# Kernel optimization log

Hardware: AMD Instinct MI355X
Metric: run time of the kernel (lower is better)

The kernel has to match this reference:

```python
"""Hybrid parallel-branch decoder trunk (2 layers), conditioned on a per-sequence vector.

Each layer (pre-RMSNorm, adaLN shift/scale/gate from c on every sub-layer):
  x = x + 1/2 * (1+g1) * SwiGLU(mod1(RMSNorm(x)))                      # macaron half-step FFN #1
  h = mod2(RMSNorm(x)); one combined projection h @ w_in -> columns for
      [RG-LRU x | RG-LRU gelu gate | stick-breaking qkv | FoX qkv | FoX forget logits | 3 merge gates]
      A: causal depthwise conv(4) -> RG-LRU scan, times gelu gate      (1024 ch, 16 blocks)
      B: stick-breaking attention, strictly causal, no softmax / no PE (8 heads x 64)
      C: forgetting attention (softmax + cumulative log-forget bias)    (8 heads x 64)
      each branch projected to D_MODEL, merged by per-channel sigmoid gates, then w_o
  x = x + (1+g2) * mixer_out
  x = x + 1/2 * (1+g3) * SwiGLU(mod3(RMSNorm(x)))                      # macaron half-step FFN #2
Final: RMSNorm with adaLN shift/scale from c.
Inputs: x (BATCH, SEQ, D_MODEL) f32, c (BATCH, D_MODEL) f32, per-layer weights stacked on a leading DEPTH axis.
Output: (BATCH, SEQ, D_MODEL).
"""
import jax, jax.numpy as jnp
from jax import lax
import numpy as np

D_MODEL = 1024
BATCH = 16
SEQ = 2048
DEPTH = 2

RG_WIDTH = 1024
RG_BLOCKS = 16
RG_BLOCK_DIM = RG_WIDTH // RG_BLOCKS
CONV_WIDTH = 4
RG_C = 8.0
SB_HEADS = 8
SB_HEAD_DIM = 64
SB_WIDTH = SB_HEADS * SB_HEAD_DIM
FOX_HEADS = 8
FOX_HEAD_DIM = 64
FOX_WIDTH = FOX_HEADS * FOX_HEAD_DIM
N_BRANCHES = 3
D_FF = 2816
Q_BLOCK = 128
N_SUBLAYERS = 3
EPS = 1e-6
IN_SIZES = (RG_WIDTH, RG_WIDTH, 3 * SB_WIDTH, 3 * FOX_WIDTH, FOX_HEADS, N_BRANCHES * D_MODEL)
N_IN = sum(IN_SIZES)


def _rmsnorm(x, gain):
    x32 = x.astype(jnp.float32)
    y = x32 * lax.rsqrt(jnp.mean(x32 * x32, axis=-1, keepdims=True) + EPS)
    return y.astype(x.dtype) * gain


def _modulate(h, shift, scale):
    return h * (1.0 + scale[:, None, :]) + shift[:, None, :]


def _swiglu(h, w1, w3, w2):
    return (jax.nn.silu(h @ w1) * (h @ w3)) @ w2


def _causal_depthwise_conv(x, w, b):
    y = lax.conv_general_dilated(
        x, w[:, None, :].astype(x.dtype), window_strides=(1,), padding=[(CONV_WIDTH - 1, 0)],
        dimension_numbers=('NWC', 'WIO', 'NWC'), feature_group_count=x.shape[-1])
    return y + b


def _block_diag(x, w, b):
    bsz, slen, _ = x.shape
    xb = x.reshape(bsz, slen, RG_BLOCKS, RG_BLOCK_DIM)
    return jnp.einsum('bsnd,nde->bsne', xb, w).reshape(bsz, slen, RG_WIDTH) + b


def _rg_lru(x, w_a, b_a, w_x, b_x, lam):
    x32 = x.astype(jnp.float32)
    r = jax.nn.sigmoid(_block_diag(x, w_a, b_a).astype(jnp.float32))
    i = jax.nn.sigmoid(_block_diag(x, w_x, b_x).astype(jnp.float32))
    log_a = -RG_C * r * jax.nn.softplus(-lam.astype(jnp.float32))
    a = jnp.exp(log_a)
    u = jnp.sqrt(-jnp.expm1(2.0 * log_a)) * (i * x32)

    def combine(left, right):
        a_l, b_l = left
        a_r, b_r = right
        return a_l * a_r, a_r * b_l + b_r

    _, h = lax.associative_scan(combine, (a, u), axis=1)
    return h.astype(x.dtype)


def _split_qkv(t, n_heads, head_dim):
    bsz, slen, _ = t.shape
    t = t.reshape(bsz, slen, 3, n_heads, head_dim).transpose(2, 0, 3, 1, 4)
    return t[0], t[1], t[2]


def _merge_heads(o):
    bsz, nh, slen, hd = o.shape
    return o.transpose(0, 2, 1, 3).reshape(bsz, slen, nh * hd)


def _stick_breaking_attention(q, k, v):
    slen, hd = q.shape[2], q.shape[3]
    scale = hd ** -0.5
    outs = []
    for blk in range(slen // Q_BLOCK):
        q0, q1 = blk * Q_BLOCK, (blk + 1) * Q_BLOCK
        z = jnp.einsum('bhqd,bhkd->bhqk', q[:, :, q0:q1], k[:, :, :q1],
                       preferred_element_type=jnp.float32) * scale
        t_idx = q0 + jnp.arange(Q_BLOCK)[:, None]
        s_idx = jnp.arange(q1)[None, :]
        strict = s_idx < t_idx
        log_keep = jnp.where(strict, jax.nn.log_sigmoid(-z), 0.0)
        suffix = lax.cumsum(log_keep, axis=3, reverse=True) - log_keep
        w = jnp.where(strict, jnp.exp(jax.nn.log_sigmoid(z) + suffix), 0.0)
        outs.append(jnp.einsum('bhqk,bhkd->bhqd', w.astype(v.dtype), v[:, :, :q1]))
    return jnp.concatenate(outs, axis=2)


def _forgetting_attention(q, k, v, log_f):
    slen, hd = q.shape[2], q.shape[3]
    scale = hd ** -0.5
    cum = lax.cumsum(log_f, axis=2)
    outs = []
    for blk in range(slen // Q_BLOCK):
        q0, q1 = blk * Q_BLOCK, (blk + 1) * Q_BLOCK
        z = jnp.einsum('bhqd,bhkd->bhqk', q[:, :, q0:q1], k[:, :, :q1],
                       preferred_element_type=jnp.float32) * scale
        z = z + cum[:, :, q0:q1, None] - cum[:, :, None, :q1]
        causal = jnp.arange(q1)[None, :] <= (q0 + jnp.arange(Q_BLOCK)[:, None])
        p = jax.nn.softmax(jnp.where(causal, z, -jnp.inf), axis=-1)
        outs.append(jnp.einsum('bhqk,bhkd->bhqd', p.astype(v.dtype), v[:, :, :q1]))
    return jnp.concatenate(outs, axis=2)


def _hybrid_mixer(h, w_in, conv_w, conv_b, rg_wa, rg_ba, rg_wx, rg_bx, rg_lam, fox_bf, merge_b,
                  w_rg, w_sb, w_fox, w_o):
    bsz, slen, _ = h.shape
    proj = h @ w_in
    cuts = np.cumsum(IN_SIZES)[:-1].tolist()
    rg_x, rg_gate, sb_qkv, fox_qkv, fox_f, merge = jnp.split(proj, cuts, axis=-1)
    xa = _causal_depthwise_conv(rg_x, conv_w, conv_b)
    ya = jax.nn.gelu(rg_gate) * _rg_lru(xa, rg_wa, rg_ba, rg_wx, rg_bx, rg_lam)
    q_b, k_b, v_b = _split_qkv(sb_qkv, SB_HEADS, SB_HEAD_DIM)
    yb = _merge_heads(_stick_breaking_attention(q_b, k_b, v_b))
    q_c, k_c, v_c = _split_qkv(fox_qkv, FOX_HEADS, FOX_HEAD_DIM)
    log_f = jax.nn.log_sigmoid((fox_f + fox_bf).astype(jnp.float32)).transpose(0, 2, 1)
    yc = _merge_heads(_forgetting_attention(q_c, k_c, v_c, log_f))
    g = jax.nn.sigmoid(merge + merge_b).reshape(bsz, slen, N_BRANCHES, D_MODEL)
    mixed = g[:, :, 0] * (ya @ w_rg) + g[:, :, 1] * (yb @ w_sb) + g[:, :, 2] * (yc @ w_fox)
    return mixed @ w_o


def setup_inputs(seed: int = 0) -> dict:
    key = jax.random.key(seed)
    ks = jax.random.split(key, 32)
    f32 = jnp.float32
    L, D = DEPTH, D_MODEL

    def nrm(k, shape, fan_in, mult=1.0):
        return jax.random.normal(k, shape, f32) * (mult * fan_in ** -0.5)

    def gain(k, shape):
        return 1.0 + 0.01 * jax.random.normal(k, shape, f32)

    def small(k, shape):
        return 0.01 * jax.random.normal(k, shape, f32)

    a_c = jax.random.uniform(ks[12], (L, RG_WIDTH), f32, 0.9, 0.999)
    a = a_c ** (1.0 / RG_C)
    rg_lam = jnp.log(a) - jnp.log1p(-a)
    return {
        "x": jax.random.normal(ks[0], (BATCH, SEQ, D), f32),
        "c": jax.random.normal(ks[1], (BATCH, D), f32),
        "ffn1_norm": gain(ks[2], (L, D)),
        "ffn1_w1": nrm(ks[3], (L, D, D_FF), D),
        "ffn1_w3": nrm(ks[4], (L, D, D_FF), D),
        "ffn1_w2": nrm(ks[5], (L, D_FF, D), D_FF),
        "mix_norm": gain(ks[6], (L, D)),
        "w_in": nrm(ks[7], (L, D, N_IN), D),
        "conv_w": nrm(ks[8], (L, CONV_WIDTH, RG_WIDTH), CONV_WIDTH),
        "conv_b": small(ks[9], (L, RG_WIDTH)),
        "rg_wa": nrm(ks[10], (L, RG_BLOCKS, RG_BLOCK_DIM, RG_BLOCK_DIM), RG_BLOCK_DIM),
        "rg_ba": small(ks[11], (L, RG_WIDTH)),
        "rg_wx": nrm(ks[13], (L, RG_BLOCKS, RG_BLOCK_DIM, RG_BLOCK_DIM), RG_BLOCK_DIM),
        "rg_bx": small(ks[14], (L, RG_WIDTH)),
        "rg_lam": rg_lam,
        "fox_bf": jax.random.uniform(ks[15], (L, FOX_HEADS), f32, 2.0, 5.0),
        "merge_b": small(ks[16], (L, N_BRANCHES * D)),
        "w_rg": nrm(ks[17], (L, RG_WIDTH, D), RG_WIDTH),
        "w_sb": nrm(ks[18], (L, SB_WIDTH, D), SB_WIDTH),
        "w_fox": nrm(ks[19], (L, FOX_WIDTH, D), FOX_WIDTH),
        "w_o": nrm(ks[20], (L, D, D), D),
        "ffn2_norm": gain(ks[21], (L, D)),
        "ffn2_w1": nrm(ks[22], (L, D, D_FF), D),
        "ffn2_w3": nrm(ks[23], (L, D, D_FF), D),
        "ffn2_w2": nrm(ks[24], (L, D_FF, D), D_FF),
        "ada_w": nrm(ks[25], (L, D, N_SUBLAYERS * 3 * D), D, 0.1),
        "ada_b": small(ks[26], (L, N_SUBLAYERS * 3 * D)),
        "final_norm": gain(ks[27], (D,)),
        "final_ada_w": nrm(ks[28], (D, 2 * D), D, 0.1),
        "final_ada_b": small(ks[29], (2 * D,)),
    }


def reference(x, c, ffn1_norm, ffn1_w1, ffn1_w3, ffn1_w2, mix_norm, w_in, conv_w, conv_b,
              rg_wa, rg_ba, rg_wx, rg_bx, rg_lam, fox_bf, merge_b, w_rg, w_sb, w_fox, w_o,
              ffn2_norm, ffn2_w1, ffn2_w3, ffn2_w2, ada_w, ada_b, final_norm, final_ada_w,
              final_ada_b):
    bsz = x.shape[0]
    c_act = jax.nn.silu(c)
    for l in range(DEPTH):
        mod = (c_act @ ada_w[l] + ada_b[l]).reshape(bsz, N_SUBLAYERS, 3, D_MODEL)
        h = _modulate(_rmsnorm(x, ffn1_norm[l]), mod[:, 0, 0], mod[:, 0, 1])
        x = x + 0.5 * (1.0 + mod[:, 0, 2])[:, None, :] * _swiglu(h, ffn1_w1[l], ffn1_w3[l], ffn1_w2[l])
        h = _modulate(_rmsnorm(x, mix_norm[l]), mod[:, 1, 0], mod[:, 1, 1])
        y = _hybrid_mixer(h, w_in[l], conv_w[l], conv_b[l], rg_wa[l], rg_ba[l], rg_wx[l], rg_bx[l],
                          rg_lam[l], fox_bf[l], merge_b[l], w_rg[l], w_sb[l], w_fox[l], w_o[l])
        x = x + (1.0 + mod[:, 1, 2])[:, None, :] * y
        h = _modulate(_rmsnorm(x, ffn2_norm[l]), mod[:, 2, 0], mod[:, 2, 1])
        x = x + 0.5 * (1.0 + mod[:, 2, 2])[:, None, :] * _swiglu(h, ffn2_w1[l], ffn2_w3[l], ffn2_w2[l])
    fm = (c_act @ final_ada_w + final_ada_b).reshape(bsz, 2, D_MODEL)
    return _modulate(_rmsnorm(x, final_norm), fm[:, 0], fm[:, 1])
```

## Files before the change

### kernel.hip

```cpp
#include <hip/hip_runtime.h>
#include <hip/hip_cooperative_groups.h>
#include <cstdio>
#include <cstdint>
namespace cg = cooperative_groups;
#ifndef SKIPM
#define SKIPM 0
#endif
#define RUN(bit) (fwd != 0 || !((SKIPM) >> (bit) & 1))
#ifndef REPM
#define REPM 0
#endif
#define REP(bit) (((REPM) >> (bit)) & 1)

#define LAS __attribute__((address_space(3)))
#define DI __device__ __forceinline__
typedef unsigned short bf16_t;
typedef short bf16x8 __attribute__((ext_vector_type(8)));
typedef short s16x4 __attribute__((ext_vector_type(4)));
typedef float f32x4 __attribute__((ext_vector_type(4)));
typedef float f32x16 __attribute__((ext_vector_type(16)));
typedef unsigned u32x4 __attribute__((ext_vector_type(4)));
typedef unsigned u32x2 __attribute__((ext_vector_type(2)));

constexpr int NB = 16, SEQ = 2048, DM = 1024, DFF = 2816, M = NB * SEQ, PP = 5120  , NADA = 9216;
constexpr int NWAVES = 8, NTHR = 512;
constexpr float EPS = 1e-6f;
constexpr float LOG2E = 1.4426950408889634f;
constexpr float C2 = 0.125f * LOG2E;
constexpr size_t MiB = 1u << 20;
constexpr size_t WS_MOD = 1 * MiB;
constexpr size_t WS_FM = WS_MOD + (size_t)2 * NB * NADA * 4;
constexpr size_t WS_LOGF = 3 * MiB;
constexpr size_t WS_GSCR = 4 * MiB;
constexpr size_t WS_WUP1 = 36 * MiB;
constexpr size_t WS_WDN1 = 47 * MiB;
constexpr size_t WS_WUP2 = 53 * MiB;
constexpr size_t WS_WDN2 = 64 * MiB;
constexpr size_t WS_WIN = 70 * MiB;
constexpr size_t WS_WG = 80 * MiB;
constexpr size_t WS_WM = 86 * MiB;
constexpr size_t WS_WO = 90 * MiB;
constexpr size_t WS_XB = 92 * MiB;
constexpr size_t WS_DLAST = 332 * MiB;
constexpr size_t WS_PROJ = 156 * MiB;
constexpr size_t WS_HID = 156 * MiB;
constexpr size_t WS_END = 476 * MiB;
constexpr int LDS_BYTES = 147456;

struct Params { const float* in[30]; float* out; unsigned char* ws; };
typedef const __attribute__((address_space(4))) Params* KP;
__device__ __forceinline__ KP kparams() { KP q = (KP)__builtin_amdgcn_kernarg_segment_ptr(); asm volatile("" : "+s"(q)); return q; }

DI unsigned cvtpk(float lo, float hi) { typedef float f2 __attribute__((ext_vector_type(2))); typedef __bf16 b2 __attribute__((ext_vector_type(2))); f2 v = {lo, hi}; b2 b = __builtin_convertvector(v, b2); return __builtin_bit_cast(unsigned, b); }
DI float bf_lo(unsigned w) { return __uint_as_float(w << 16); }
DI float bf_hi(unsigned w) { return __uint_as_float(w & 0xffff0000u); }
DI float bf1(bf16_t v) { return __uint_as_float(((unsigned)v) << 16); }
DI bf16_t f2bf(float f) { return (bf16_t)(cvtpk(f, 0.f) & 0xffffu); }
DI float fexp2(float x) { return __builtin_amdgcn_exp2f(x); }
DI float flog2(float x) { return __builtin_amdgcn_logf(x); }
DI float frcp(float x) { return __builtin_amdgcn_rcpf(x); }
DI float sigmoidf(float v) { return frcp(1.f + fexp2(-v * LOG2E)); }
DI int opaque_tid() { int t = threadIdx.x; asm volatile("" : "+v"(t)); return t; }
DI float wave_sum(float v) {
#pragma unroll
    for (int o = 1; o < 64; o <<= 1) v += __shfl_xor(v, o);
    return v;
}
#define MFMA32(a, b, c) __builtin_amdgcn_mfma_f32_32x32x16_bf16((a), (b), (c), 0, 0, 0)
#define MFMA16(a, b, c) __builtin_amdgcn_mfma_f32_16x16x32_bf16((a), (b), (c), 0, 0, 0)

namespace pg8 {
constexpr int BM = 256, BK = 64, HALF = 128, HTB = HALF * BK * 2, STAGE_BYTES = 8 * HTB, NXCD = 8, WGM = 8;
DI int lds_byte(int r, int c) { const int st = (r >> 4) * 2 + (c >> 5), rr = r & 15, cc = c & 31, ob = rr * 64 + cc * 2; return st * 1024 + (ob ^ (((ob >> 9) & 1) << 5)); }
DI void stage_rc(int b, int& R, int& C) { const int st = b / 1024, sb = b % 1024, swz = sb ^ (((sb >> 9) & 1) << 5); R = (st >> 1) * 16 + swz / 64; C = (st & 1) * 32 + (swz % 64) / 2; }
DI int perm32(int rho) { const int n = rho >> 4, i = rho & 15; return 8 * (i >> 2) + 4 * n + (i & 3); }

enum { MODE_SWIGLU = 0, MODE_RESID = 1, MODE_PROJ = 2, MODE_GATE = 3, MODE_BRANCH = 4 };
struct Unit { const char* A; const char* B; unsigned lda, ldb; int nt, mode, pm, pn, aux; };
struct EpiCtx { bf16_t* hid; bf16_t* proj; bf16_t* hbuf; const float* mod; const float* merge_b; bf16_t* gscr; int dry; };

DI void tile_of(int L, int nM, int nN, int& pm, int& pn) {
    const int nwg = nM * nN; int wgid = L;
    { const int q = nwg / NXCD, r = nwg % NXCD, xcd = wgid % NXCD, off = wgid / NXCD; wgid = (xcd < r ? xcd * (q + 1) : r * (q + 1) + (xcd - r) * q) + off; }
    const int nig = WGM * nN, gid = wgid / nig, fm = gid * WGM, gsz = (nM - fm) < WGM ? (nM - fm) : WGM;
    pm = fm + ((wgid % nig) % gsz); pn = (wgid % nig) / gsz;
}

struct Sched {
    int kind, G, c, sub;
    const char *A0, *B0, *A1, *B1;
    DI bool next(int i, Unit& u) const {
        if (kind == 0) { const long L = (long)i * G + c; if (L >= 128 * 22) return false; tile_of((int)L, 128, 22, u.pm, u.pn);
            u.lda = 2048u; u.ldb = 2048u; u.A = A0 + (size_t)u.pm * 256 * 2048; u.B = B0 + (size_t)u.pn * 256 * 2048; u.nt = 16; u.mode = MODE_SWIGLU; u.aux = 0; return true; }
        if (kind == 1) { const long L = (long)i * G + c; if (L >= 128 * 4) return false; tile_of((int)L, 128, 4, u.pm, u.pn);
            u.lda = 5632u; u.ldb = 5632u; u.A = A0 + (size_t)u.pm * 256 * 5632; u.B = B0 + (size_t)u.pn * 256 * 5632; u.nt = 44; u.mode = MODE_RESID; u.aux = sub; return true; }
        if (kind == 2) { const long L = (long)i * G + c; if (L >= 128 * 20) return false; tile_of((int)L, 128, 20, u.pm, u.pn);
            u.lda = 2048u; u.ldb = 2048u; u.A = A0 + (size_t)u.pm * 256 * 2048; u.B = B0 + (size_t)u.pn * 256 * 2048; u.nt = 16; u.mode = MODE_PROJ; u.aux = 0; return true; }
        if (kind == 3) { if (i != 0) return false; tile_of(c, 128, 4, u.pm, u.pn); const int j = sub; u.aux = j;
            u.lda = 2048u; u.ldb = 2048u; u.A = A0 + (size_t)u.pm * 256 * 2048; u.B = B0 + (size_t)(j * 1024 + u.pn * 256) * 2048; u.nt = 16; u.mode = MODE_GATE; return true; }
        if (kind == 5) { if (i != 0) return false; tile_of(c, 128, 4, u.pm, u.pn); const int j = sub; u.aux = j;
// ... 29 lines not shown
#pragma unroll
                for (int bj = 0; bj < 2; ++bj) { const f32x4 v0 = acc[ai][bj][m][0], v1 = acc[ai][bj][m][1];
                    u32x4 w; w.x = cvtpk(v0[0], v0[1]); w.y = cvtpk(v0[2], v0[3]); w.z = cvtpk(v1[0], v1[1]); w.w = cvtpk(v1[2], v1[3]);
                    *(u32x4*)(rowp + bj * HALF) = w; }
            }
    } else if (u.mode == MODE_PROJ) {
        const float sc = (u.pn == 8 || u.pn == 9 || u.pn == 14 || u.pn == 15) ? C2 : 1.0f;
#pragma unroll
        for (int ai = 0; ai < 2; ++ai)
#pragma unroll
            for (int m = 0; m < 4; ++m) {
                bf16_t* rowp = E.proj + (size_t)(row0 + ai * HALF + m * 16) * PP + u.pn * BM + colw;
#pragma unroll
                for (int bj = 0; bj < 2; ++bj) { const f32x4 v0 = acc[ai][bj][m][0] * sc, v1 = acc[ai][bj][m][1] * sc;
                    u32x4 w; w.x = cvtpk(v0[0], v0[1]); w.y = cvtpk(v0[2], v0[3]); w.z = cvtpk(v1[0], v1[1]); w.w = cvtpk(v1[2], v1[3]);
                    *(u32x4*)(rowp + bj * HALF) = w; }
            }
    } else if (u.mode == MODE_GATE) {
        const float* bp = E.merge_b + u.aux * 1024 + u.pn * BM + colw;
        f32x4 bv[2][2];
#pragma unroll
        for (int bj = 0; bj < 2; ++bj)
#pragma unroll
            for (int n = 0; n < 2; ++n) bv[bj][n] = *(const f32x4*)(bp + bj * HALF + 4 * n);
#pragma unroll
        for (int ai = 0; ai < 2; ++ai)
#pragma unroll
            for (int m = 0; m < 4; ++m)
#pragma unroll
                for (int bj = 0; bj < 2; ++bj) { float o[8];
#pragma unroll
                    for (int n = 0; n < 2; ++n)
#pragma unroll
                        for (int e = 0; e < 4; ++e) o[4 * n + e] = sigmoidf(acc[ai][bj][m][n][e] + bv[bj][n][e]);
                    u32x4 w; w.x = cvtpk(o[0], o[1]); w.y = cvtpk(o[2], o[3]); w.z = cvtpk(o[4], o[5]); w.w = cvtpk(o[6], o[7]);
                    *(u32x4*)(E.gscr + ((size_t)(((ai * 4 + m) * 2 + bj) * NTHR) + tid) * 8) = w; }
    } else {
        const float dm = (E.dry && u.aux != 0) ? 0.0f : 1.0f;
#pragma unroll
        for (int ai = 0; ai < 2; ++ai)
#pragma unroll
            for (int m = 0; m < 4; ++m) {
                bf16_t* rowp = E.proj + (size_t)(row0 + ai * HALF + m * 16) * PP + u.pn * BM + colw;
#pragma unroll
                for (int bj = 0; bj < 2; ++bj) {
                    const u32x4 g = *(const u32x4*)(E.gscr + ((size_t)(((ai * 4 + m) * 2 + bj) * NTHR) + tid) * 8);
                    float o[8];
                    o[0] = dm * bf_lo(g.x) * acc[ai][bj][m][0][0]; o[1] = dm * bf_hi(g.x) * acc[ai][bj][m][0][1]; o[2] = dm * bf_lo(g.y) * acc[ai][bj][m][0][2]; o[3] = dm * bf_hi(g.y) * acc[ai][bj][m][0][3];
                    o[4] = dm * bf_lo(g.z) * acc[ai][bj][m][1][0]; o[5] = dm * bf_hi(g.z) * acc[ai][bj][m][1][1]; o[6] = dm * bf_lo(g.w) * acc[ai][bj][m][1][2]; o[7] = dm * bf_hi(g.w) * acc[ai][bj][m][1][3];
                    if (u.aux != 0) { const u32x4 q = *(const u32x4*)(rowp + bj * HALF);
                        o[0] += bf_lo(q.x); o[1] += bf_hi(q.x); o[2] += bf_lo(q.y); o[3] += bf_hi(q.y); o[4] += bf_lo(q.z); o[5] += bf_hi(q.z); o[6] += bf_lo(q.w); o[7] += bf_hi(q.w); }
                    u32x4 w; w.x = cvtpk(o[0], o[1]); w.y = cvtpk(o[2], o[3]); w.z = cvtpk(o[4], o[5]); w.w = cvtpk(o[6], o[7]);
                    *(u32x4*)(rowp + bj * HALF) = w; }
                if (m & 1) asm volatile("" ::: "memory");
            }
    }
}

DI void gemm_phase(LAS unsigned char* lds, const Sched& S, const EpiCtx& E) {
    const int tid = opaque_tid(), wid = __builtin_amdgcn_readfirstlane(tid >> 6), lane = tid & 63, wr = wid >> 2, wc = wid & 3, fr = lane & 15, fq = lane >> 4;
    int R0, C0; stage_rc(tid * 16, R0, C0);
    const int Rb0 = (R0 & ~31) + perm32(R0 & 31);
    const size_t kstep = (size_t)(BK * 2);
    const unsigned ldsw = (unsigned)wid * 1024u;
    const int aoff = lds_byte(wr * 64 + fr, fq * 8), boff = lds_byte(wc * 32 + fr, fq * 8);
#define PG8_SA(b, h) (((b) * 2 + (h)) * HTB)
#define PG8_SB(b, h) ((4 + (b) * 2 + (h)) * HTB)
#define PG8_STAGE(bufoff, gbase, v0, ld) do { \
        __builtin_amdgcn_global_load_lds((const unsigned*)((const char*)(gbase) + (v0)), (LAS unsigned*)(lds + (bufoff) + ldsw), 16, 0, 0); \
        __builtin_amdgcn_global_load_lds((const unsigned*)((const char*)(gbase) + (size_t)(ld) * 64 + (v0)), (LAS unsigned*)(lds + (bufoff) + ldsw + 8192), 16, 0, 0); } while (0)
#define PG8_LDA(dst, b, h) do { _Pragma("unroll") for (int m = 0; m < 4; ++m) _Pragma("unroll") for (int k = 0; k < 2; ++k) dst[m][k] = *(const LAS bf16x8*)(lds + PG8_SA(b, h) + aoff + m * 2048 + k * 1024); } while (0)
#define PG8_LDB(dst, b, h) do { _Pragma("unroll") for (int n = 0; n < 2; ++n) _Pragma("unroll") for (int k = 0; k < 2; ++k) dst[n][k] = *(const LAS bf16x8*)(lds + PG8_SB(b, h) + boff + n * 2048 + k * 1024); } while (0)
#define PG8_MMA(ai, bj, At, Bt) do { __builtin_amdgcn_s_setprio(1); _Pragma("unroll") for (int m = 0; m < 4; ++m) _Pragma("unroll") for (int n = 0; n < 2; ++n) _Pragma("unroll") for (int k = 0; k < 2; ++k) \
        acc[ai][bj][m][n] = __builtin_amdgcn_mfma_f32_16x16x32_bf16(Bt[n][k], At[m][k], acc[ai][bj][m][n], 0, 0, 0); __builtin_amdgcn_s_setprio(0); } while (0)
#define PG8_WAIT_V(n) asm volatile("s_waitcnt vmcnt(" #n ")" ::: "memory")
#define PG8_WAIT_L(n) asm volatile("s_waitcnt lgkmcnt(" #n ")" ::: "memory")
#define PG8_BAR __builtin_amdgcn_s_barrier()
#define PG8_SCHED __builtin_amdgcn_sched_barrier(0)
    Unit cur, nxt; int ui = 0;
    if (!S.next(0, cur)) return;
    f32x4 acc[2][2][4][2];
#pragma unroll
    for (int a = 0; a < 2; ++a)
#pragma unroll
        for (int b = 0; b < 2; ++b)
#pragma unroll
            for (int m = 0; m < 4; ++m)
#pragma unroll
                for (int n = 0; n < 2; ++n) acc[a][b][m][n] = (f32x4){0.f, 0.f, 0.f, 0.f};
    bf16x8 At[4][2], B0[2][2], B1[2][2];
    const char* cA = cur.A; const char* cB = cur.B;
    unsigned vA0 = (unsigned)R0 * cur.lda + (unsigned)C0 * 2u, vB0 = (unsigned)Rb0 * cur.ldb + (unsigned)C0 * 2u;
    unsigned lA = cur.lda, lB = cur.ldb;
    size_t hA = (size_t)HALF * cur.lda, hB = (size_t)HALF * cur.ldb;
    PG8_STAGE(PG8_SB(0, 0), cB, vB0, lB); PG8_STAGE(PG8_SB(0, 1), cB + hB, vB0, lB); PG8_STAGE(PG8_SA(0, 0), cA, vA0, lA); PG8_STAGE(PG8_SA(0, 1), cA + hA, vA0, lA);
    if (wr == 1) PG8_BAR;
    PG8_WAIT_V(2); PG8_BAR;
    PG8_STAGE(PG8_SB(1, 0), cB + kstep, vB0, lB); PG8_STAGE(PG8_SA(1, 0), cA + kstep, vA0, lA); PG8_STAGE(PG8_SB(1, 1), cB + hB + kstep, vB0, lB);
    PG8_WAIT_V(6); PG8_BAR;
    for (;;) {
        const bool has_next = S.next(ui + 1, nxt);
        const char* nA = has_next ? nxt.A : cA; const char* nB = has_next ? nxt.B : cB;
        const unsigned nlda = has_next ? nxt.lda : cur.lda, nldb = has_next ? nxt.ldb : cur.ldb;
        const unsigned nvA0 = (unsigned)R0 * nlda + (unsigned)C0 * 2u, nvB0 = (unsigned)Rb0 * nldb + (unsigned)C0 * 2u;
        const size_t nhA = (size_t)HALF * nlda, nhB = (size_t)HALF * nldb;
        const int nt = cur.nt;
        for (int t = 0; t < nt; t += 2) {
// ... 192 lines not shown
#pragma unroll
            for (int j = 0; j < 4; ++j) t += (v[i][j][0] * v[i][j][0] + v[i][j][1] * v[i][j][1]) + (v[i][j][2] * v[i][j][2] + v[i][j][3] * v[i][j][3]);
            ss[i] = t; }
        if (mode == 1 || (dsub >= 0 && mode != 3)) {
#pragma unroll
            for (int i = 0; i < RPW; ++i)
#pragma unroll
                for (int j = 0; j < 4; ++j) { u32x2 w; w.x = cvtpk(v[i][j][0], v[i][j][1]); w.y = cvtpk(v[i][j][2], v[i][j][3]); __builtin_nontemporal_store(w, (u32x2*)(xb + (size_t)(m0 + i) * DM + 4 * lane + 256 * j)); }
        }
#pragma unroll
        for (int o = 1; o < 64; o <<= 1) {
#pragma unroll
            for (int i = 0; i < RPW; ++i) ss[i] += __shfl_xor(ss[i], o);
        }
#pragma unroll
        for (int i = 0; i < RPW; ++i) {
            const int m = m0 + i;
            const float r = 1.0f / sqrtf(ss[i] * (1.0f / DM) + EPS);
            f32x4 hv[4];
#pragma unroll
            for (int j = 0; j < 4; ++j) hv[j] = (v[i][j] * r) * sc[j] + sh[j];
            if (mode == 3) {
#pragma unroll
                for (int j = 0; j < 4; ++j) *(f32x4*)(p->out + (size_t)m * DM + 4 * lane + 256 * j) = hv[j];
            } else {
#pragma unroll
                for (int j = 0; j < 4; ++j) { u32x2 w; w.x = cvtpk(hv[j][0], hv[j][1]); w.y = cvtpk(hv[j][2], hv[j][3]); *(u32x2*)(hout + (size_t)m * DM + 4 * lane + 256 * j) = w; }
            }
            if (mode == 2) {
                float d[8];
                const LAS float* wq = wfT + 4 * lane; asm volatile("" : "+v"(wq));
#pragma unroll
                for (int jj = 0; jj < 8; ++jj) { float s = 0.f;
#pragma unroll
                    for (int j = 0; j < 4; ++j) { const f32x4 w = *(const LAS f32x4*)(wq + jj * 1024 + 256 * j); s += (hv[j][0] * w[0] + hv[j][1] * w[1]) + (hv[j][2] * w[2] + hv[j][3] * w[3]); }
                    d[jj] = s; }
#pragma unroll
                for (int o = 1; o < 64; o <<= 1) {
#pragma unroll
                    for (int jj = 0; jj < 8; ++jj) d[jj] += __shfl_xor(d[jj], o);
                }
                if (lane < 8) { float dv = d[0];
#pragma unroll
                    for (int jj = 1; jj < 8; ++jj) dv = (lane == jj) ? d[jj] : dv;
                    const float z = dv + p->in[15][l * 8 + lane];
                    const float ls = -(fmaxf(-z, 0.f) + log1pf(__expf(-fabsf(z))));
                    ((float*)(p->ws + WS_LOGF))[((size_t)b * 8 + lane) * SEQ + (m & (SEQ - 1))] = ls; }
            }
        }
    }
    if (mode == 2) __syncthreads();
}

constexpr int RG_TC = 128;
constexpr int RG_RGX = 0;
constexpr int RG_XAB = 16768;
constexpr int RG_WAT = RG_XAB + 18432;
constexpr int RG_WXT = RG_WAT + 9216;
constexpr int RG_AS = RG_WXT + 9216;
constexpr int RG_US = RG_AS + 34816;
constexpr int RG_CARRY = RG_US + 34816;
constexpr int RG_HST = RG_CARRY + 4096;
static_assert(RG_HST + 512 <= LDS_BYTES, "rg lds");

DI void rg_unit(int l, int b, int n, LAS unsigned char* lds, int dry = 0) {
    const KP p = kparams();
    const int tid = opaque_tid(), lane = tid & 63, wid = __builtin_amdgcn_readfirstlane(tid >> 6);
    bf16_t* proj = (bf16_t*)(p->ws + WS_PROJ);
    const int c0 = n * 64;
    const float* convw = p->in[8] + (size_t)l * 4 * 1024; const float* convb = p->in[9] + (size_t)l * 1024;
    const float* wa = p->in[10] + ((size_t)l * 16 + n) * 4096; const float* wx = p->in[12] + ((size_t)l * 16 + n) * 4096;
    const float* ba = p->in[11] + (size_t)l * 1024 + c0; const float* bx = p->in[13] + (size_t)l * 1024 + c0; const float* lam = p->in[14] + (size_t)l * 1024 + c0;
    LAS bf16_t* rgx = (LAS bf16_t*)(lds + RG_RGX); LAS bf16_t* xab = (LAS bf16_t*)(lds + RG_XAB);
    LAS bf16_t* wat = (LAS bf16_t*)(lds + RG_WAT); LAS bf16_t* wxt = (LAS bf16_t*)(lds + RG_WXT);
    LAS float* As = (LAS float*)(lds + RG_AS); LAS float* Us = (LAS float*)(lds + RG_US);
    LAS float* carry = (LAS float*)(lds + RG_CARRY); LAS float* hst = (LAS float*)(lds + RG_HST);
    const size_t rowbase = (size_t)b * SEQ;
    const int pr0 = tid >> 3, pc = tid & 7;
    const bf16_t* xsrc = proj + rowbase * PP + c0 + pc * 8;
    u32x4 x0, x1, x2;
    { const u32x4 z4 = (u32x4){0u, 0u, 0u, 0u};
      x0 = (pr0 - 3 >= 0) ? *(const u32x4*)(xsrc + (size_t)(pr0 - 3) * PP) : z4;
      x1 = *(const u32x4*)(xsrc + (size_t)(pr0 + 64 - 3) * PP);
      x2 = z4; if (tid < 24) x2 = *(const u32x4*)(xsrc + (size_t)(pr0 + 128 - 3) * PP); }
    for (int i = tid; i < 4096; i += NTHR) { const int d = i >> 6, e = i & 63; wat[e * 72 + d] = f2bf(wa[i]); wxt[e * 72 + d] = f2bf(wx[i]); }
    if (tid < 128) hst[tid] = 0.f;
    const float cw0 = convw[c0 + lane], cw1 = convw[1024 + c0 + lane], cw2 = convw[2048 + c0 + lane], cw3 = convw[3072 + c0 + lane], cbv = convb[c0 + lane];
    float bae[4], bxe[4], spe[4];
#pragma unroll
    for (int ei = 0; ei < 4; ++ei) { const int e = 16 * ei + (lane & 15); bae[ei] = ba[e]; bxe[ei] = bx[e]; const float lm = lam[e];
        spe[ei] = -8.0f * (fmaxf(-lm, 0.f) + log1pf(__expf(-fabsf(lm)))); }
    *(LAS u32x4*)(rgx + pr0 * 64 + pc * 8) = x0; *(LAS u32x4*)(rgx + (pr0 + 64) * 64 + pc * 8) = x1; if (tid < 24) *(LAS u32x4*)(rgx + (pr0 + 128) * 64 + pc * 8) = x2;
    __syncthreads();
#define LDS_BAR() do { asm volatile("s_waitcnt lgkmcnt(0)" ::: "memory"); __builtin_amdgcn_s_barrier(); asm volatile("" ::: "memory"); } while (0)
    for (int ch = 0; ch < SEQ / RG_TC; ++ch) {
        const int t0 = ch * RG_TC;
        bf16_t* gp = proj + (rowbase + t0 + 16 * wid) * PP + 1024 + c0 + lane;
        unsigned gq[16];
#pragma unroll
        for (int s2 = 0; s2 < 16; ++s2) gq[s2] = gp[(size_t)s2 * PP];
        const bool more = ch + 1 < SEQ / RG_TC;
        if (more) { const bf16_t* xs = xsrc + (size_t)(t0 + RG_TC - 3) * PP;
            x0 = *(const u32x4*)(xs + (size_t)pr0 * PP); x1 = *(const u32x4*)(xs + (size_t)(pr0 + 64) * PP); if (tid < 24) x2 = *(const u32x4*)(xs + (size_t)(pr0 + 128) * PP); }
#pragma unroll 4
        for (int i = 0; i < 16; ++i) { const int t = wid + 8 * i;
            const float v0 = bf1(rgx[(t + 0) * 64 + lane]), v1 = bf1(rgx[(t + 1) * 64 + lane]), v2 = bf1(rgx[(t + 2) * 64 + lane]), v3 = bf1(rgx[(t + 3) * 64 + lane]);
            const float xa = cbv + cw0 * v0 + cw1 * v1 + cw2 * v2 + cw3 * v3;
            Us[t * 68 + lane] = xa; xab[t * 72 + lane] = f2bf(xa); }
        LDS_BAR();
        {
            const int row = lane & 15, quad = lane >> 4;
            const bf16x8 a0 = *(const LAS bf16x8*)(xab + (16 * wid + row) * 72 + quad * 8), a1 = *(const LAS bf16x8*)(xab + (16 * wid + row) * 72 + 32 + quad * 8);
#pragma unroll
            for (int ei = 0; ei < 4; ++ei) {
                const bf16x8 ba0 = *(const LAS bf16x8*)(wat + (16 * ei + row) * 72 + quad * 8), ba1 = *(const LAS bf16x8*)(wat + (16 * ei + row) * 72 + 32 + quad * 8);
                const bf16x8 bx0 = *(const LAS bf16x8*)(wxt + (16 * ei + row) * 72 + quad * 8), bx1 = *(const LAS bf16x8*)(wxt + (16 * ei + row) * 72 + 32 + quad * 8);
                f32x4 rr = (f32x4){0.f, 0.f, 0.f, 0.f}, ii = (f32x4){0.f, 0.f, 0.f, 0.f};
                rr = MFMA16(a0, ba0, rr); rr = MFMA16(a1, ba1, rr);
                ii = MFMA16(a0, bx0, ii); ii = MFMA16(a1, bx1, ii);
#pragma unroll
                for (int jj = 0; jj < 4; ++jj) { const int t = 16 * wid + quad * 4 + jj, e = 16 * ei + row;
                    const float r = sigmoidf(rr[jj] + bae[ei]), ig = sigmoidf(ii[jj] + bxe[ei]);
                    const float la = r * spe[ei];
                    const float a = fexp2(la * LOG2E);
                    const float x2l = 2.0f * la;
                    const float ser = -x2l * (1.0f + x2l * (0.5f + x2l * (0.16666667f + x2l * (0.041666668f + x2l * (0.0083333338f + x2l * 0.0013888889f)))));
                    const float om = (x2l > -0.5f) ? ser : (1.0f - a * a);
                    const float sq = sqrtf(om);
                    const float xa = Us[t * 68 + e];
                    Us[t * 68 + e] = sq * ig * xa; As[t * 68 + e] = a; }
            }
        }
        LDS_BAR();
        {
            float P = 1.f, H = 0.f;
#pragma unroll
            for (int s2 = 0; s2 < 16; ++s2) { const int t = 16 * wid + s2; const float a = As[t * 68 + lane], u = Us[t * 68 + lane]; H = a * H + u; P *= a; }
            carry[(wid * 64 + lane) * 2] = P; carry[(wid * 64 + lane) * 2 + 1] = H;
            if (more) { *(LAS u32x4*)(rgx + pr0 * 64 + pc * 8) = x0; *(LAS u32x4*)(rgx + (pr0 + 64) * 64 + pc * 8) = x1; if (tid < 24) *(LAS u32x4*)(rgx + (pr0 + 128) * 64 + pc * 8) = x2; }
        }
        LDS_BAR();
        {
            float h = hst[(ch & 1) * 64 + lane];
            for (int s2 = 0; s2 < wid; ++s2) h = carry[(s2 * 64 + lane) * 2] * h + carry[(s2 * 64 + lane) * 2 + 1];
#pragma unroll
            for (int s2 = 0; s2 < 16; ++s2) { const int t = 16 * wid + s2; const float a = As[t * 68 + lane], u = Us[t * 68 + lane]; h = a * h + u;
                const float gx = bf1((bf16_t)gq[s2]);
                const float y2 = 1.5957691216f * (gx + 0.044715f * gx * gx * gx);
                const float ge = gx * sigmoidf(y2);
                if (!dry) gp[(size_t)s2 * PP] = f2bf(ge * h); }
            if (wid == 7) hst[((ch + 1) & 1) * 64 + lane] = h;
        }
        LDS_BAR();
    }
}
#undef LDS_BAR

constexpr int AT_K = 0, AT_V = 18432, AT_BIAS = 36864, AT_SCAN = AT_BIAS + 8192;
DI int crow(int r, int h) { return (r & 3) + 8 * (r >> 2) + 4 * h; }
DI s16x4 vtr(const LAS unsigned char* pp) { typedef short v4i16_t __attribute__((ext_vector_type(4))); return __builtin_bit_cast(s16x4, __builtin_amdgcn_ds_read_tr16_b64_v4i16((LAS v4i16_t*)pp)); }

template <bool SB>
DI void attn_unit(int b, int h, int qb, LAS unsigned char* lds, int dry = 0) {
    const KP p = kparams();
    const int tid = opaque_tid(), lane = tid & 63, wid = __builtin_amdgcn_readfirstlane(tid >> 6), r32 = lane & 31, hi = lane >> 5;
    bf16_t* proj = (bf16_t*)(p->ws + WS_PROJ);
    const int colQ = (SB ? 2048 : 3584) + h * 64, colK = colQ + 512, colV = colQ + 1024;
    const size_t rowbase = (size_t)b * SEQ;
    const int qmin = qb * 256 + wid * 32, qmax = qmin + 31, qrow = qmin + r32;
    const int NT = 4 * (qb + 1);
    LAS float* bias = (LAS float*)(lds + AT_BIAS);
    bf16x8 qr[4];
    { const bf16_t* qp = proj + (rowbase + qrow) * PP + colQ + hi * 8;
#pragma unroll
      for (int d0 = 0; d0 < 4; ++d0) qr[d0] = *(const bf16x8*)(qp + d0 * 16); }
    const int srow = tid >> 3, sch = tid & 7;
    const bf16_t* kg = proj + (rowbase + srow) * PP + colK + sch * 8;
    const bf16_t* vg = proj + (rowbase + srow) * PP + colV + sch * 8;
    const int soff = srow * 144 + sch * 16;
    const int jfirst = SB ? NT - 1 : 0;
    const u32x4 kreg0 = *(const u32x4*)(kg + (size_t)jfirst * 64 * PP), vreg0 = *(const u32x4*)(vg + (size_t)jfirst * 64 * PP);
    if (!SB) {
        const float* lf = (const float*)(p->ws + WS_LOGF) + ((size_t)b * 8 + h) * SEQ;
        LAS float* scanw = (LAS float*)(lds + AT_SCAN);
        const int n = 256 * (qb + 1);
        f32x4 v = (f32x4){0.f, 0.f, 0.f, 0.f};
        if (4 * tid < n) v = *(const f32x4*)(lf + 4 * tid);
        const float s1 = v[0], s2 = s1 + v[1], s3 = s2 + v[2], s4 = s3 + v[3];
        float sc = s4;
#pragma unroll
        for (int o = 1; o < 64; o <<= 1) { const float t = __shfl_up(sc, o); if (lane >= o) sc += t; }
        if (lane == 63) scanw[wid] = sc;
        __syncthreads();
        float off = sc - s4;
        for (int w = 0; w < wid; ++w) off += scanw[w];
        if (4 * tid < n) { f32x4 o; o[0] = -(off + s1) * LOG2E; o[1] = -(off + s2) * LOG2E; o[2] = -(off + s3) * LOG2E; o[3] = -(off + s4) * LOG2E; *(LAS f32x4*)(bias + 4 * tid) = o; }
    }
    *(LAS u32x4*)(lds + AT_K + soff) = kreg0; *(LAS u32x4*)(lds + AT_V + soff) = vreg0;
    __syncthreads();
    f32x16 y0, y1;
#pragma unroll
    for (int i = 0; i < 16; ++i) { y0[i] = 0.f; y1[i] = 0.f; }
    float mrun = -INFINITY, lrun = 0.f, carry = 0.f;
    LAS unsigned* xflag = (LAS unsigned*)(lds + AT_SCAN + 64);
    for (int it = 0; it < NT; ++it) {
        const int j = SB ? NT - 1 - it : it, buf = it & 1;
        const bool more = it + 1 < NT; const int jn = SB ? j - 1 : j + 1;
        u32x4 kreg, vreg;
        if (more) { kreg = *(const u32x4*)(kg + (size_t)jn * 64 * PP); vreg = *(const u32x4*)(vg + (size_t)jn * 64 * PP); }
// ... 145 lines not shown
DI void xcd_barrier(const XcdBarrier& b) {
    asm volatile("s_waitcnt vmcnt(0)" ::: "memory");
    __syncthreads();
    if (threadIdx.x == 0) {
        unsigned* bar = b.bar;
        __builtin_amdgcn_s_waitcnt(0);
        unsigned nloc = b.st[0], nx = b.st[1];
        if (nloc == 0u) { xcd_barrier_complete(bar, b.x, nloc, nx); b.st[0] = nloc; b.st[1] = nx; }
        const unsigned old = xb_add(&bar[XB_XSUB(b.x)], 1u);
        const unsigned gen = old / nloc;
        if (old + 1u == (gen + 1u) * nloc) {
            __builtin_amdgcn_fence(__ATOMIC_RELEASE, "agent");
            asm volatile("s_waitcnt vmcnt(0)" ::: "memory");
            const unsigned og = xb_add(&bar[XB_TOP], 1u);
            const unsigned tg = og / nx;
            if (og + 1u == (tg + 1u) * nx) xb_add(&bar[XB_TOPGEN], 1u);
            else XB_SPIN(xb_ld(&bar[XB_TOPGEN]) == tg, bar);
            __builtin_amdgcn_fence(__ATOMIC_ACQUIRE, "agent");
            xb_add(&bar[XB_XGEN(b.x)], 1u);
            asm volatile("s_waitcnt vmcnt(0)" ::: "memory");
        } else {
            XB_SPIN(xb_ld(&bar[XB_XGEN(b.x)]) == gen, bar);
            __builtin_amdgcn_fence(__ATOMIC_ACQUIRE, "agent");
            asm volatile("s_waitcnt vmcnt(0)" ::: "memory");
        }
    }
    __syncthreads();
}

template <int KIND>
DI void run_gemm(LAS unsigned char* lds, int l, int ffn, int c, int sub, int dry = 0) {
    const KP p = kparams();
    unsigned char* ws = p->ws;
    pg8::EpiCtx E; E.hid = (bf16_t*)(ws + WS_HID); E.proj = (bf16_t*)(ws + WS_PROJ); E.hbuf = (KIND == 1 && l == 1 && ffn == 1) ? (bf16_t*)(ws + WS_DLAST) : (bf16_t*)p->out;
    E.mod = (const float*)(ws + WS_MOD) + (size_t)l * NB * NADA; E.merge_b = p->in[16] + (size_t)l * 3072;
    E.gscr = (bf16_t*)(ws + WS_GSCR) + (size_t)blockIdx.x * 65536; E.dry = dry;
    pg8::Sched S; S.kind = KIND; S.G = gridDim.x; S.c = c; S.sub = sub; S.A1 = nullptr; S.B1 = nullptr;
    if (KIND == 0) { S.A0 = (const char*)p->out; S.B0 = (const char*)(ws + (ffn ? WS_WUP2 : WS_WUP1)); }
    else if (KIND == 1) { S.A0 = (const char*)(ws + WS_HID); S.B0 = (const char*)(ws + (ffn ? WS_WDN2 : WS_WDN1)); }
    else if (KIND == 2) { S.A0 = (const char*)p->out; S.B0 = (const char*)(ws + WS_WIN); }
    else if (KIND == 3) { S.A0 = (const char*)p->out; S.B0 = (const char*)(ws + WS_WG); }
    else if (KIND == 5) { S.A0 = (const char*)(ws + WS_PROJ); S.B0 = (const char*)(ws + WS_WM); }
    else { S.A0 = (const char*)(ws + WS_PROJ); S.B0 = (const char*)(ws + WS_WO); }
    pg8::gemm_phase(lds, S, E);
}

__global__ void __launch_bounds__(NTHR, 2) fwd_megakernel(Params p_unused) {
    extern __shared__ __attribute__((aligned(16))) unsigned char lds_raw[];
    LAS unsigned char* lds = (LAS unsigned char*)lds_raw;
    cg::grid_group grid = cg::this_grid();
    const int G = gridDim.x, bx = blockIdx.x;
    { const KP p = kparams(); unsigned* bw = (unsigned*)p->ws;
      if (bx == 0) for (int i = threadIdx.x; i < XCD_BAR_WORDS; i += NTHR) __hip_atomic_store(bw + i, 0u, __ATOMIC_RELAXED, __HIP_MEMORY_SCOPE_AGENT);
      if (threadIdx.x < 2) ((volatile LAS unsigned*)(lds + 131072))[threadIdx.x] = 0u; }
#define GW_ARGS (int)(bx * NWAVES + __builtin_amdgcn_readfirstlane(opaque_tid() >> 6)), G * NWAVES

#ifndef NFWD
#define NFWD 1
#endif
    XcdBarrier xbar; xbar.bar = nullptr; xbar.x = 0; xbar.st = nullptr;
    for (int fwd = 0; fwd < NFWD; ++fwd) {
    if (REP(0)) for (int u = bx; u < 160; u += G) ada_unit(u, lds);
    if (RUN(0)) for (int u = bx; u < 160; u += G) ada_unit(u, lds);
    if (REP(1)) convert_weights(0, lds, GW_ARGS);
    if (RUN(1)) convert_weights(0, lds, GW_ARGS);
    if (fwd == 0) { grid.sync(); xbar = xcd_barrier_post((unsigned*)kparams()->ws, (volatile LAS unsigned*)(lds + 131072)); }
    else { XcdBarrier b_ = xbar; b_.bar = (unsigned*)kparams()->ws; xcd_barrier(b_); }
#define SEAM() do { XcdBarrier b_ = xbar; b_.bar = (unsigned*)kparams()->ws; xcd_barrier(b_); if (REP(16)) xcd_barrier(b_); } while (0)

    for (int l = 0; l < 2; ++l) {
        if (REP(1)) if (l == 1) convert_weights(1, lds, GW_ARGS);
        if (REP(2)) if (l == 0) norm_phase(l, 1, 0, lds, GW_ARGS);
        if (RUN(1)) if (l == 1) convert_weights(1, lds, GW_ARGS);
        if (RUN(2)) { if (l == 0) norm_phase(l, 1, 0, lds, GW_ARGS); else norm_phase(l, 0, 0, lds, GW_ARGS, 2, 0); }
        SEAM();
        if (REP(3)) run_gemm<0>(lds, l, 0, bx, 0, 1);
        if (RUN(3)) run_gemm<0>(lds, l, 0, bx, 0);
        SEAM();
        if (REP(4)) run_gemm<1>(lds, l, 0, bx, 0, 1);
        if (RUN(4)) run_gemm<1>(lds, l, 0, bx, 0);
        SEAM();
        if (RUN(5)) norm_phase(l, 2, 1, lds, GW_ARGS, 0, l);
        SEAM();
        if (REP(6)) run_gemm<2>(lds, l, 0, bx, 0, 1);
        if (RUN(6)) run_gemm<2>(lds, l, 0, bx, 0);
        SEAM();
        if (REPM & 0x380) {
        for (int u = bx; u < 256 + 2048; u += G) {
            if (u < 256) { if (REP(7)) rg_unit(l, u >> 4, u & 15, lds, 1); }
            else { const int a = u - 256, lv = a >> 8, cc = a & 255, qb = 7 - lv, bh = cc >> 1; const int ty = (((0x99 >> qb) ^ cc) & 1) ? 0 : 1;
                if (ty == 0) { if (REP(8)) attn_unit<true>(bh >> 3, bh & 7, qb, lds, 1); } else { if (REP(9)) attn_unit<false>(bh >> 3, bh & 7, qb, lds, 1); } }
        }
        }
        for (int u = bx; u < 256 + 2048; u += G) {
            if (u < 256) { if (RUN(7)) rg_unit(l, u >> 4, u & 15, lds); }
            else { const int a = u - 256, lv = a >> 8, cc = a & 255, qb = 7 - lv, bh = cc >> 1;
                const int ty = (((0x99 >> qb) ^ cc) & 1) ? 0 : 1;
                if (ty == 0) { if (RUN(8)) attn_unit<true>(bh >> 3, bh & 7, qb, lds); } else { if (RUN(9)) attn_unit<false>(bh >> 3, bh & 7, qb, lds); } }
        }
        SEAM();
        if (RUN(10)) {
            for (int L = bx; L < 512; L += G)
                for (int j = 0; j < 3; ++j) { if (REP(10)) { run_gemm<3>(lds, l, 0, L, j, 1); run_gemm<5>(lds, l, 0, L, j, 1); } run_gemm<3>(lds, l, 0, L, j); run_gemm<5>(lds, l, 0, L, j); }
        }
        SEAM();
        if (REP(11)) run_gemm<4>(lds, l, 0, bx, 1, 1);
        if (RUN(11)) run_gemm<4>(lds, l, 0, bx, 1);
        SEAM();
        if (RUN(12)) norm_phase(l, 0, 2, lds, GW_ARGS, 1, l);
        SEAM();
        if (REP(13)) run_gemm<0>(lds, l, 1, bx, 0, 1);
        if (RUN(13)) run_gemm<0>(lds, l, 1, bx, 0);
        SEAM();
        if (REP(14)) run_gemm<1>(lds, l, 1, bx, 2, 1);
        if (RUN(14)) run_gemm<1>(lds, l, 1, bx, 2);
        SEAM();
    }
    if (RUN(15)) norm_phase(0, 3, 0, lds, GW_ARGS, 2, 1);
    if (fwd + 1 < NFWD) SEAM();
// ... 25 lines not shown
```

Before: 4.796 ms.

## Double-buffer RG-LRU scan LDS tiles to cut per-chunk block barriers

```diff
diff --git a/kernel.hip b/kernel.hip
--- a/kernel.hip
+++ b/kernel.hip
@@ -46,6 +46,7 @@
 constexpr size_t WS_HID = 156 * MiB;
 constexpr size_t WS_END = 476 * MiB;
 constexpr int LDS_BYTES = 147456;
+constexpr int LDS_CTL = LDS_BYTES - 64;
 
 struct Params { const float* in[30]; float* out; unsigned char* ws; };
 typedef const __attribute__((address_space(4))) Params* KP;
@@ -181,7 +182,7 @@
                         o[0] += bf_lo(q.x); o[1] += bf_hi(q.x); o[2] += bf_lo(q.y); o[3] += bf_hi(q.y); o[4] += bf_lo(q.z); o[5] += bf_hi(q.z); o[6] += bf_lo(q.w); o[7] += bf_hi(q.w); }
                     u32x4 w; w.x = cvtpk(o[0], o[1]); w.y = cvtpk(o[2], o[3]); w.z = cvtpk(o[4], o[5]); w.w = cvtpk(o[6], o[7]);
                     *(u32x4*)(rowp + bj * HALF) = w; }
-                if (m & 1) asm volatile("" ::: "memory");
+                asm volatile("" ::: "memory");
             }
     }
 }
@@ -480,16 +481,16 @@
     if (mode == 2) __syncthreads();
 }
 
-constexpr int RG_TC = 128;
+constexpr int RG_TC = 128, RG_P = 66;
 constexpr int RG_RGX = 0;
-constexpr int RG_XAB = 16768;
+constexpr int RG_XAB = 2 * 16768;
 constexpr int RG_WAT = RG_XAB + 18432;
 constexpr int RG_WXT = RG_WAT + 9216;
 constexpr int RG_AS = RG_WXT + 9216;
-constexpr int RG_US = RG_AS + 34816;
-constexpr int RG_CARRY = RG_US + 34816;
-constexpr int RG_HST = RG_CARRY + 4096;
-static_assert(RG_HST + 512 <= LDS_BYTES, "rg lds");
+constexpr int RG_US = RG_AS + 33792;
+constexpr int RG_CARRY = RG_US + 33792;
+constexpr int RG_HST = RG_CARRY + 8192;
+static_assert(RG_HST + 512 <= LDS_CTL, "rg lds");
 
 DI void rg_unit(int l, int b, int n, LAS unsigned char* lds, int dry = 0) {
     const KP p = kparams();
@@ -499,10 +500,10 @@
     const float* convw = p->in[8] + (size_t)l * 4 * 1024; const float* convb = p->in[9] + (size_t)l * 1024;
     const float* wa = p->in[10] + ((size_t)l * 16 + n) * 4096; const float* wx = p->in[12] + ((size_t)l * 16 + n) * 4096;
     const float* ba = p->in[11] + (size_t)l * 1024 + c0; const float* bx = p->in[13] + (size_t)l * 1024 + c0; const float* lam = p->in[14] + (size_t)l * 1024 + c0;
-    LAS bf16_t* rgx = (LAS bf16_t*)(lds + RG_RGX); LAS bf16_t* xab = (LAS bf16_t*)(lds + RG_XAB);
+    LAS bf16_t* xab = (LAS bf16_t*)(lds + RG_XAB);
     LAS bf16_t* wat = (LAS bf16_t*)(lds + RG_WAT); LAS bf16_t* wxt = (LAS bf16_t*)(lds + RG_WXT);
     LAS float* As = (LAS float*)(lds + RG_AS); LAS float* Us = (LAS float*)(lds + RG_US);
-    LAS float* carry = (LAS float*)(lds + RG_CARRY); LAS float* hst = (LAS float*)(lds + RG_HST);
+    LAS float* hst = (LAS float*)(lds + RG_HST);
     const size_t rowbase = (size_t)b * SEQ;
     const int pr0 = tid >> 3, pc = tid & 7;
     const bf16_t* xsrc = proj + rowbase * PP + c0 + pc * 8;
@@ -518,11 +519,16 @@
 #pragma unroll
     for (int ei = 0; ei < 4; ++ei) { const int e = 16 * ei + (lane & 15); bae[ei] = ba[e]; bxe[ei] = bx[e]; const float lm = lam[e];
         spe[ei] = -8.0f * (fmaxf(-lm, 0.f) + log1pf(__expf(-fabsf(lm)))); }
-    *(LAS u32x4*)(rgx + pr0 * 64 + pc * 8) = x0; *(LAS u32x4*)(rgx + (pr0 + 64) * 64 + pc * 8) = x1; if (tid < 24) *(LAS u32x4*)(rgx + (pr0 + 128) * 64 + pc * 8) = x2;
+    { LAS bf16_t* rg0 = (LAS bf16_t*)(lds + RG_RGX);
+      *(LAS u32x4*)(rg0 + pr0 * 64 + pc * 8) = x0; *(LAS u32x4*)(rg0 + (pr0 + 64) * 64 + pc * 8) = x1; if (tid < 24) *(LAS u32x4*)(rg0 + (pr0 + 128) * 64 + pc * 8) = x2; }
     __syncthreads();
 #define LDS_BAR() do { asm volatile("s_waitcnt lgkmcnt(0)" ::: "memory"); __builtin_amdgcn_s_barrier(); asm volatile("" ::: "memory"); } while (0)
+#define LDS_WAVE() asm volatile("s_waitcnt lgkmcnt(0)" ::: "memory")
     for (int ch = 0; ch < SEQ / RG_TC; ++ch) {
-        const int t0 = ch * RG_TC;
+        const int t0 = ch * RG_TC, par = ch & 1;
+        const LAS bf16_t* rgx = (const LAS bf16_t*)(lds + RG_RGX + par * 16768);
+        LAS bf16_t* rgn = (LAS bf16_t*)(lds + RG_RGX + (par ^ 1) * 16768);
+        LAS float* carry = (LAS float*)(lds + RG_CARRY + par * 4096);
         bf16_t* gp = proj + (rowbase + t0 + 16 * wid) * PP + 1024 + c0 + lane;
         unsigned gq[16];
 #pragma unroll
@@ -530,12 +536,15 @@
         const bool more = ch + 1 < SEQ / RG_TC;
         if (more) { const bf16_t* xs = xsrc + (size_t)(t0 + RG_TC - 3) * PP;
             x0 = *(const u32x4*)(xs + (size_t)pr0 * PP); x1 = *(const u32x4*)(xs + (size_t)(pr0 + 64) * PP); if (tid < 24) x2 = *(const u32x4*)(xs + (size_t)(pr0 + 128) * PP); }
-#pragma unroll 4
-        for (int i = 0; i < 16; ++i) { const int t = wid + 8 * i;
-            const float v0 = bf1(rgx[(t + 0) * 64 + lane]), v1 = bf1(rgx[(t + 1) * 64 + lane]), v2 = bf1(rgx[(t + 2) * 64 + lane]), v3 = bf1(rgx[(t + 3) * 64 + lane]);
-            const float xa = cbv + cw0 * v0 + cw1 * v1 + cw2 * v2 + cw3 * v3;
-            Us[t * 68 + lane] = xa; xab[t * 72 + lane] = f2bf(xa); }
-        LDS_BAR();
+        {
+            const LAS bf16_t* rp = rgx + (16 * wid) * 64 + lane;
+            float v0 = bf1(rp[0]), v1 = bf1(rp[64]), v2 = bf1(rp[128]);
+#pragma unroll
+            for (int i = 0; i < 16; ++i) { const int t = 16 * wid + i; const float v3 = bf1(rp[(i + 3) * 64]);
+                const float xa = cbv + cw0 * v0 + cw1 * v1 + cw2 * v2 + cw3 * v3;
+                Us[t * RG_P + lane] = xa; xab[t * 72 + lane] = f2bf(xa); v0 = v1; v1 = v2; v2 = v3; }
+        }
+        LDS_WAVE();
         {
             const int row = lane & 15, quad = lane >> 4;
             const bf16x8 a0 = *(const LAS bf16x8*)(xab + (16 * wid + row) * 72 + quad * 8), a1 = *(const LAS bf16x8*)(xab + (16 * wid + row) * 72 + 32 + quad * 8);
@@ -555,34 +564,35 @@
                     const float ser = -x2l * (1.0f + x2l * (0.5f + x2l * (0.16666667f + x2l * (0.041666668f + x2l * (0.0083333338f + x2l * 0.0013888889f)))));
                     const float om = (x2l > -0.5f) ? ser : (1.0f - a * a);
                     const float sq = sqrtf(om);
-                    const float xa = Us[t * 68 + e];
-                    Us[t * 68 + e] = sq * ig * xa; As[t * 68 + e] = a; }
+                    const float xa = Us[t * RG_P + e];
+                    Us[t * RG_P + e] = sq * ig * xa; As[t * RG_P + e] = a; }
             }
+        }
+        LDS_WAVE();
+        {
+            float P = 1.f, H = 0.f;
+#pragma unroll
+            for (int s2 = 0; s2 < 16; ++s2) { const int t = 16 * wid + s2; const float a = As[t * RG_P + lane], u = Us[t * RG_P + lane]; H = a * H + u; P *= a; }
+            carry[(wid * 64 + lane) * 2] = P; carry[(wid * 64 + lane) * 2 + 1] = H;
+            if (more) { *(LAS u32x4*)(rgn + pr0 * 64 + pc * 8) = x0; *(LAS u32x4*)(rgn + (pr0 + 64) * 64 + pc * 8) = x1; if (tid < 24) *(LAS u32x4*)(rgn + (pr0 + 128) * 64 + pc * 8) = x2; }
         }
         LDS_BAR();
         {
-            float P = 1.f, H = 0.f;
-#pragma unroll
-            for (int s2 = 0; s2 < 16; ++s2) { const int t = 16 * wid + s2; const float a = As[t * 68 + lane], u = Us[t * 68 + lane]; H = a * H + u; P *= a; }
-            carry[(wid * 64 + lane) * 2] = P; carry[(wid * 64 + lane) * 2 + 1] = H;
-            if (more) { *(LAS u32x4*)(rgx + pr0 * 64 + pc * 8) = x0; *(LAS u32x4*)(rgx + (pr0 + 64) * 64 + pc * 8) = x1; if (tid < 24) *(LAS u32x4*)(rgx + (pr0 + 128) * 64 + pc * 8) = x2; }
-        }
-        LDS_BAR();
-        {
-            float h = hst[(ch & 1) * 64 + lane];
+            float h = hst[par * 64 + lane];
             for (int s2 = 0; s2 < wid; ++s2) h = carry[(s2 * 64 + lane) * 2] * h + carry[(s2 * 64 + lane) * 2 + 1];
 #pragma unroll
-            for (int s2 = 0; s2 < 16; ++s2) { const int t = 16 * wid + s2; const float a = As[t * 68 + lane], u = Us[t * 68 + lane]; h = a * h + u;
+            for (int s2 = 0; s2 < 16; ++s2) { const int t = 16 * wid + s2; const float a = As[t * RG_P + lane], u = Us[t * RG_P + lane]; h = a * h + u;
                 const float gx = bf1((bf16_t)gq[s2]);
                 const float y2 = 1.5957691216f * (gx + 0.044715f * gx * gx * gx);
                 const float ge = gx * sigmoidf(y2);
                 if (!dry) gp[(size_t)s2 * PP] = f2bf(ge * h); }
-            if (wid == 7) hst[((ch + 1) & 1) * 64 + lane] = h;
-        }
-        LDS_BAR();
-    }
-}
+            if (wid == 7) hst[(par ^ 1) * 64 + lane] = h;
+        }
+    }
+    LDS_BAR();
 #undef LDS_BAR
+#undef LDS_WAVE
+}
 
 constexpr int AT_K = 0, AT_V = 18432, AT_BIAS = 36864, AT_SCAN = AT_BIAS + 8192;
 DI int crow(int r, int h) { return (r & 3) + 8 * (r >> 2) + 4 * h; }
@@ -834,7 +844,7 @@
     const int G = gridDim.x, bx = blockIdx.x;
     { const KP p = kparams(); unsigned* bw = (unsigned*)p->ws;
       if (bx == 0) for (int i = threadIdx.x; i < XCD_BAR_WORDS; i += NTHR) __hip_atomic_store(bw + i, 0u, __ATOMIC_RELAXED, __HIP_MEMORY_SCOPE_AGENT);
-      if (threadIdx.x < 2) ((volatile LAS unsigned*)(lds + 131072))[threadIdx.x] = 0u; }
+      if (threadIdx.x < 2) ((volatile LAS unsigned*)(lds + LDS_CTL))[threadIdx.x] = 0u; }
 #define GW_ARGS (int)(bx * NWAVES + __builtin_amdgcn_readfirstlane(opaque_tid() >> 6)), G * NWAVES
 
 #ifndef NFWD
@@ -846,7 +856,7 @@
     if (RUN(0)) for (int u = bx; u < 160; u += G) ada_unit(u, lds);
     if (REP(1)) convert_weights(0, lds, GW_ARGS);
     if (RUN(1)) convert_weights(0, lds, GW_ARGS);
-    if (fwd == 0) { grid.sync(); xbar = xcd_barrier_post((unsigned*)kparams()->ws, (volatile LAS unsigned*)(lds + 131072)); }
+    if (fwd == 0) { grid.sync(); xbar = xcd_barrier_post((unsigned*)kparams()->ws, (volatile LAS unsigned*)(lds + LDS_CTL)); }
     else { XcdBarrier b_ = xbar; b_.bar = (unsigned*)kparams()->ws; xcd_barrier(b_); }
 #define SEAM() do { XcdBarrier b_ = xbar; b_.bar = (unsigned*)kparams()->ws; xcd_barrier(b_); if (REP(16)) xcd_barrier(b_); } while (0)
 
```

Measured after the change: 4.766 ms (median of 2 runs). No clear change (-0.6%).
